# Kernel optimization log

Measured on AMD Instinct MI355X. Metric: run time of the kernel, lower is better.

Reference implementation:

```python
import math
import jax, jax.numpy as jnp
from jax import lax

D_MODEL = 1024
BATCH = 2
SEQ = 8192
DEPTH = 4

D_MIX = D_MODEL
POOL_WIDTH = 256
POOL_WINDOWS = (2, 4, 8, 16)
POOL_GROUP = POOL_WIDTH // len(POOL_WINDOWS)
NSA_HEADS = 8
HEAD_DIM = 64
NSA_WIDTH = NSA_HEADS * HEAD_DIM
NSA_KV_HEADS = 2
NSA_REP = NSA_HEADS // NSA_KV_HEADS
KV_WIDTH = NSA_KV_HEADS * HEAD_DIM
CMP_BLOCK = 32
CMP_STRIDE = 16
CMP_HIDDEN = 128
SLC_BLOCK = 64
SLC_TOP_N = 16
WINDOW = 512
Q_BLOCK = 128
ROPE_THETA = 10000.0
FORCE_BONUS = 1e4
NEG_INF = -1e30
SSM_WIDTH = 256
SSM_GROUP = 16
SSM_GROUPS = SSM_WIDTH // SSM_GROUP
SSM_STATE = 64
DT_MIN = 1e-3
DT_MAX = 1e-1
D_FF = 2816
LN_EPS = 1e-5
ALPHA = (2.0 * DEPTH) ** 0.25
BETA = (8.0 * DEPTH) ** -0.25
IN_COLS = POOL_WIDTH + NSA_WIDTH + 6 * KV_WIDTH + 3 * NSA_HEADS + SSM_WIDTH
SPLITS = (POOL_WIDTH,
          POOL_WIDTH + NSA_WIDTH,
          POOL_WIDTH + NSA_WIDTH + 6 * KV_WIDTH,
          POOL_WIDTH + NSA_WIDTH + 6 * KV_WIDTH + 3 * NSA_HEADS)


def layer_norm(x, g, b):
    xf = x.astype(jnp.float32)
    mu = jnp.mean(xf, axis=-1, keepdims=True)
    var = jnp.mean(jnp.square(xf - mu), axis=-1, keepdims=True)
    return ((xf - mu) * lax.rsqrt(var + LN_EPS) * g + b).astype(x.dtype)


def swiglu(x, w_in, w_out):
    gate, up = jnp.split(x @ w_in, 2, axis=-1)
    return (jax.nn.silu(gate) * up) @ w_out


def rope_tables(seq):
    inv = 1.0 / (ROPE_THETA ** (jnp.arange(0, HEAD_DIM, 2, dtype=jnp.float32) / HEAD_DIM))
    ang = jnp.arange(seq, dtype=jnp.float32)[:, None] * inv[None, :]
    return jnp.cos(ang), jnp.sin(ang)


def apply_rope(x, cos, sin):
    x1, x2 = jnp.split(x, 2, axis=-1)
    c = cos.astype(x.dtype)
    s = sin.astype(x.dtype)
    return jnp.concatenate([x1 * c - x2 * s, x2 * c + x1 * s], axis=-1)


def pool_mixer(u, w_pool, scale):
    bsz, seq, _ = u.shape
    uf = u.astype(jnp.float32)
    maxw = POOL_WINDOWS[-1]
    csum = jnp.pad(jnp.cumsum(uf, axis=1), ((0, 0), (maxw, 0), (0, 0)))
    t = jnp.arange(seq, dtype=jnp.float32)[None, :, None]
    outs = []
    for gidx, w in enumerate(POOL_WINDOWS):
        sl = slice(gidx * POOL_GROUP, (gidx + 1) * POOL_GROUP)
        tot = csum[:, maxw:, sl] - csum[:, maxw - w:maxw - w + seq, sl]
        outs.append(tot / jnp.minimum(t + 1.0, float(w)) - uf[..., sl])
    pooled = jnp.stack(outs, axis=2).astype(u.dtype)
    mixed = jnp.einsum('bsgc,gcd->bsgd', pooled, w_pool)
    return mixed.reshape(bsz, seq, POOL_WIDTH) * scale


def nsa_mixer(q, k_cmp, v_cmp, k_slc, v_slc, k_win, v_win, gates,
              pe_k, pe_v, ck_w1, ck_w2, cv_w1, cv_w2):
    bsz, _, seq, _ = q.shape
    n_cmp = (seq - CMP_BLOCK) // CMP_STRIDE + 1
    n_slc = seq // SLC_BLOCK
    n_sel = min(SLC_TOP_N, n_slc)
    n_qb = seq // Q_BLOCK
    scale = HEAD_DIM ** -0.5

    cidx = jnp.arange(n_cmp)[:, None] * CMP_STRIDE + jnp.arange(CMP_BLOCK)[None, :]
    cmp_start = cidx[:, 0]
    cmp_end = cidx[:, -1]

    def compress(k, pe, w1, w2):
        kb = (k[:, :, cidx] + pe).reshape(bsz, NSA_KV_HEADS, n_cmp, CMP_BLOCK * HEAD_DIM)
        return jax.nn.gelu(kb @ w1) @ w2

    kc = compress(k_cmp, pe_k, ck_w1, ck_w2)
    vc = compress(v_cmp, pe_v, cv_w1, cv_w2)

    slc_start = jnp.arange(n_slc) * SLC_BLOCK
    overlap = ((cmp_start[:, None] < slc_start[None, :] + SLC_BLOCK)
               & (cmp_end[:, None] >= slc_start[None, :])).astype(jnp.float32)

    ks_blocks = k_slc.reshape(bsz, NSA_KV_HEADS, n_slc, SLC_BLOCK, HEAD_DIM)
    vs_blocks = v_slc.reshape(bsz, NSA_KV_HEADS, n_slc, SLC_BLOCK, HEAD_DIM)
    pad = ((0, 0), (0, 0), (WINDOW, 0), (0, 0))
    kw_pad = jnp.pad(k_win, pad)
    vw_pad = jnp.pad(v_win, pad)
    bi = jnp.arange(bsz)[:, None, None, None]
    gi = jnp.arange(NSA_KV_HEADS)[None, :, None, None]
    blk_ids = jnp.arange(n_slc)
    in_blk = jnp.arange(SLC_BLOCK)
    win_off = jnp.arange(WINDOW + Q_BLOCK)

    def masked_softmax(s, mask):
        s = jnp.where(mask, s.astype(jnp.float32) * scale, NEG_INF)
        return jnp.where(mask, jax.nn.softmax(s, axis=-1), 0.0)

    def one_block(args):
        qb, gb, q0 = args
        tq = q0 + jnp.arange(Q_BLOCK)
        valid_c = cmp_end[None, :] <= tq[:, None]
        p_c = masked_softmax(jnp.einsum('bgrqd,bgcd->bgrqc', qb, kc), valid_c)
        o_cmp = jnp.einsum('bgrqc,bgcd->bgrqd', p_c.astype(vc.dtype), vc)
        imp = jnp.einsum('bgrqc,cj->bgqj', p_c, overlap)
        cur = tq // SLC_BLOCK
        forced = ((blk_ids[None, :] == 0) | (blk_ids[None, :] == cur[:, None])
                  | (blk_ids[None, :] == cur[:, None] - 1))
        imp = jnp.where(forced, imp + FORCE_BONUS, imp)
        imp = jnp.where(slc_start[None, :] <= tq[:, None], imp, NEG_INF)
        _, sel = lax.top_k(imp, n_sel)
        ks = ks_blocks[bi, gi, sel].reshape(bsz, NSA_KV_HEADS, Q_BLOCK, n_sel * SLC_BLOCK, HEAD_DIM)
        vs = vs_blocks[bi, gi, sel].reshape(bsz, NSA_KV_HEADS, Q_BLOCK, n_sel * SLC_BLOCK, HEAD_DIM)
        kpos = (sel[..., None] * SLC_BLOCK + in_blk).reshape(bsz, NSA_KV_HEADS, Q_BLOCK, n_sel * SLC_BLOCK)
        valid_s = (kpos <= tq[None, None, :, None])[:, :, None]
        p_s = masked_softmax(jnp.einsum('bgrqd,bgqkd->bgrqk', qb, ks), valid_s)
        o_slc = jnp.einsum('bgrqk,bgqkd->bgrqd', p_s.astype(vs.dtype), vs)
        kw = lax.dynamic_slice_in_dim(kw_pad, q0, WINDOW + Q_BLOCK, axis=2)
        vw = lax.dynamic_slice_in_dim(vw_pad, q0, WINDOW + Q_BLOCK, axis=2)
        kwpos = q0 - WINDOW + win_off
        dist = tq[:, None] - kwpos[None, :]
        valid_w = (dist >= 0) & (dist < WINDOW) & (kwpos[None, :] >= 0)
        p_w = masked_softmax(jnp.einsum('bgrqd,bgkd->bgrqk', qb, kw), valid_w)
        o_win = jnp.einsum('bgrqk,bgkd->bgrqd', p_w.astype(vw.dtype), vw)
        return gb[..., 0:1] * o_cmp + gb[..., 1:2] * o_slc + gb[..., 2:3] * o_win

    q_blocks = jnp.moveaxis(q.reshape(bsz, NSA_KV_HEADS, NSA_REP, n_qb, Q_BLOCK, HEAD_DIM), 3, 0)
    g_blocks = jnp.moveaxis(gates.reshape(bsz, NSA_KV_HEADS, NSA_REP, n_qb, Q_BLOCK, 3), 3, 0)
    starts = jnp.arange(n_qb, dtype=jnp.int32) * Q_BLOCK
    out = lax.map(one_block, (q_blocks, g_blocks, starts))
    out = jnp.moveaxis(out, 0, 3).reshape(bsz, NSA_HEADS, seq, HEAD_DIM)
    return out.transpose(0, 2, 1, 3).reshape(bsz, seq, NSA_WIDTH)


def s5_mixer(u, lam_re, lam_im, log_dt, b_re, b_im, c_re, c_im, d_skip, glu_w, glu_b):
    bsz, seq, _ = u.shape
    uf = u.astype(jnp.float32).reshape(bsz, seq, SSM_GROUPS, SSM_GROUP)
    dt = jnp.exp(log_dt.astype(jnp.float32))[:, None]
    lr = lam_re.astype(jnp.float32)
    li = lam_im.astype(jnp.float32)
    mag = jnp.exp(lr * dt)
    ar = mag * jnp.cos(li * dt)
    ai = mag * jnp.sin(li * dt)
    den = lr * lr + li * li
    fr = ((ar - 1.0) * lr + ai * li) / den
    fi = (ai * lr - (ar - 1.0) * li) / den
    br = b_re.astype(jnp.float32)
    bim = b_im.astype(jnp.float32)
    bbr = fr[..., None] * br - fi[..., None] * bim
    bbi = fr[..., None] * bim + fi[..., None] * br
    xr = jnp.einsum('bsgc,gpc->bsgp', uf, bbr)
    xi = jnp.einsum('bsgc,gpc->bsgp', uf, bbi)
    a_r = jnp.broadcast_to(ar, xr.shape)
    a_i = jnp.broadcast_to(ai, xr.shape)

    def combine(e1, e2):
        a1r, a1i, b1r, b1i = e1
        a2r, a2i, b2r, b2i = e2
        return (a2r * a1r - a2i * a1i, a2r * a1i + a2i * a1r,
                a2r * b1r - a2i * b1i + b2r, a2r * b1i + a2i * b1r + b2i)

    _, _, hr, hi = lax.associative_scan(combine, (a_r, a_i, xr, xi), axis=1)
    y = (jnp.einsum('bsgp,gcp->bsgc', hr, c_re.astype(jnp.float32))
         - jnp.einsum('bsgp,gcp->bsgc', hi, c_im.astype(jnp.float32))
         + d_skip.astype(jnp.float32) * uf)
    y = jax.nn.gelu(y.reshape(bsz, seq, SSM_WIDTH)).astype(u.dtype)
    return y * jax.nn.sigmoid(y @ glu_w + glu_b)


def hybrid_mixer(h, cos, sin, w_in, w_out, pool_w, pool_scale,
                 pe_k, pe_v, ck_w1, ck_w2, cv_w1, cv_w2,
                 lam_re, lam_im, log_dt, b_re, b_im, c_re, c_im, d_skip, glu_w, glu_b):
    bsz, seq, _ = h.shape
    z = h @ w_in
    u_pool, q, kv, g, u_ssm = jnp.split(z, SPLITS, axis=-1)
    q = apply_rope(q.reshape(bsz, seq, NSA_HEADS, HEAD_DIM).transpose(0, 2, 1, 3), cos, sin)
    kv = kv.reshape(bsz, seq, 6, NSA_KV_HEADS, HEAD_DIM).transpose(2, 0, 3, 1, 4)
    k_cmp = apply_rope(kv[0], cos, sin)
    k_slc = apply_rope(kv[2], cos, sin)
    k_win = apply_rope(kv[4], cos, sin)
    gates = jax.nn.sigmoid(g).reshape(bsz, seq, NSA_HEADS, 3).transpose(0, 2, 1, 3)
    o_pool = pool_mixer(u_pool, pool_w, pool_scale)
    o_nsa = nsa_mixer(q, k_cmp, kv[1], k_slc, kv[3], k_win, kv[5], gates,
                      pe_k, pe_v, ck_w1, ck_w2, cv_w1, cv_w2)
    o_ssm = s5_mixer(u_ssm, lam_re, lam_im, log_dt, b_re, b_im, c_re, c_im, d_skip, glu_w, glu_b)
    return jnp.concatenate([o_pool, o_nsa.astype(o_pool.dtype), o_ssm.astype(o_pool.dtype)], axis=-1) @ w_out


def setup_inputs(seed: int = 0) -> dict:
    key = jax.random.key(seed)
    ks = jax.random.split(key, 32)
    nrm = lambda k, shape, s: jax.random.normal(k, shape, jnp.float32) * s
# ... rest of the reference not shown
```

## Files before the change

### kernel.hip

```cpp
#include <hip/hip_runtime.h>
#include <hip/hip_cooperative_groups.h>
#include <stdint.h>
#include <type_traits>
#include <cstdio>
namespace cg = cooperative_groups;

#ifndef MULTI
#define MULTI 0
#endif

#define DEVI __device__ __forceinline__
#define TIDX tid_()
#define LAS __attribute__((address_space(3)))
typedef unsigned short bf16_t;
typedef short bf16x8 __attribute__((ext_vector_type(8)));
typedef short bf16x4 __attribute__((ext_vector_type(4)));
typedef float f32x4 __attribute__((ext_vector_type(4)));
typedef float f32x2v __attribute__((ext_vector_type(2)));
typedef unsigned u32x4 __attribute__((ext_vector_type(4)));
typedef unsigned u32x2 __attribute__((ext_vector_type(2)));

constexpr int T_ = 16384, S_ = 8192, D_ = 1024, DFF = 2816, NIN = 1920, NINSRC = 1816;
constexpr float ALPHA = 1.6817928305074290f;
constexpr float LOG2E = 1.4426950408889634f;
// ... 350 lines not shown
                }
        } else {
            f32x4 g4[4], b4[4];
#pragma unroll
            for (int ni = 0; ni < 4; ++ni) {
                const int col = tn * 128 + wc * 64 + ni * 16 + quad * 4;
                g4[ni] = *(const f32x4*)(lg + col) * ALPHA; b4[ni] = *(const f32x4*)(lb + col) * ALPHA;
            }
#pragma unroll
            for (int mi = 0; mi < 4; ++mi) {
                const int row = tm * 128 + wr * 64 + mi * 16 + l16;
                const f32x2v st = stats[row];
#pragma unroll
                for (int ni = 0; ni < 4; ++ni) {
                    const size_t idx = (size_t)row * D_ + tn * 128 + wc * 64 + ni * 16 + quad * 4;
                    const f32x4 rv = *(const f32x4*)(hbuf + idx);
                    *(f32x4*)(hbuf + idx) = ((rv - st[0]) * st[1]) * g4[ni] + b4[ni] + acc[mi][ni] * bscale;
                }
            }
        }
        tm = tm2; tn = tn2; have = have2;
    }
}

DEVI void phase_ln(const Params& p, int l, int which, bool last) {
    float* hbuf = (float*)(p.ws + OFF_H);
    bf16_t* hb = (bf16_t*)(p.ws + OFF_HB);
    float* dst = last ? p.out : hbuf;
    const float* g = p.ln_g + (size_t)(l * 3 + which) * D_;
    const float* b = p.ln_b + (size_t)(l * 3 + which) * D_;
    const int lane = TIDX & 63, wave = wave_();
    const int stride = gridDim.x * 4;
    int row = blockIdx.x * 4 + wave;
    f32x4 nx[4];
    if (row < T_) {
#pragma unroll
        for (int i = 0; i < 4; ++i) nx[i] = *(const f32x4*)(hbuf + (size_t)row * D_ + i * 256 + lane * 4);
    }
    for (; row < T_; row += stride) {
        f32x4 v[4];
#pragma unroll
        for (int i = 0; i < 4; ++i) v[i] = nx[i];
        const int rn = row + stride < T_ ? row + stride : row;
#pragma unroll
        for (int i = 0; i < 4; ++i) nx[i] = *(const f32x4*)(hbuf + (size_t)rn * D_ + i * 256 + lane * 4);
        float s = 0.f;
#pragma unroll
        for (int i = 0; i < 4; ++i) s += (v[i][0] + v[i][1]) + (v[i][2] + v[i][3]);
#pragma unroll
        for (int o = 32; o > 0; o >>= 1) s += __shfl_xor(s, o);
        const float mu = s * (1.0f / 1024.0f);
        float q = 0.f;
#pragma unroll
        for (int i = 0; i < 4; ++i) { const f32x4 d = v[i] - mu; q += (d[0] * d[0] + d[1] * d[1]) + (d[2] * d[2] + d[3] * d[3]); }
#pragma unroll
        for (int o = 32; o > 0; o >>= 1) q += __shfl_xor(q, o);
        const float rstd = rsqrtf(q * (1.0f / 1024.0f) + 1e-5f);
#pragma unroll
        for (int i = 0; i < 4; ++i) {
            const int c0 = i * 256 + lane * 4;
            const f32x4 gg = *(const f32x4*)(g + c0), bb = *(const f32x4*)(b + c0);
            const f32x4 o = (v[i] - mu) * rstd * gg + bb;
            if (last) *(f32x4*)(dst + (size_t)row * D_ + c0) = o;
            else { u32x2 pk; pk.x = pk_bf16(o[0], o[1]); pk.y = pk_bf16(o[2], o[3]); *(u32x2*)(hb + (size_t)row * D_ + c0) = pk; }
        }
        if (!last && lane == 0) ((f32x2v*)(p.ws + OFF_STATS))[row] = (f32x2v){mu, rstd};
    }
}

DEVI void phase_inproj(const Params& p, int l, bf16_t* smem) {
    unsigned char* ws = p.ws;
    const bf16_t* A = (const bf16_t*)(ws + OFF_HB);
    const bf16_t* Bt = (const bf16_t*)(ws + OFF_W + (size_t)l * SZ_LAYER + OL_WINT);
    const float* cosT = (const float*)(ws + OFF_COS);
    const float* sinT = (const float*)(ws + OFF_SIN);
    bf16_t* qo = (bf16_t*)(ws + OFF_Q);
    float* upool = (float*)(ws + OFF_UPOOL);
    float* ussm = (float*)(ws + OFF_USSM);
    float* gates = (float*)(ws + OFF_GATES);
    const int lane = TIDX & 63, wave = wave_(), wr = wave >> 1, wc = wave & 1, l16 = lane & 15, quad = lane >> 4;
    for (int it = 0;; ++it) {
        int tm, tn; if (!tile_map(it, 15, tm, tn)) break;
        f32x4 acc[4][4];
        const bf16_t* Ab = A + (size_t)tm * 128 * 1024;
        const int cb = tn * 128 + wc * 64;
        const int row0 = tm * 128 + wr * 64;
        if (tn == 9 || tn == 11) {
            gemm_tile<false>(acc, [&](int r) { return Ab + (size_t)r * 1024; }, 64, Bt + (size_t)tn * 128 * 1024, 1024, smem);
            const int g = ((cb - 768) >> 6) & 1;
            bf16_t* dst = (bf16_t*)(ws + (tn == 9 ? OFF_VSLCT : OFF_VWINT));
#pragma unroll
            for (int mi = 0; mi < 4; ++mi) {
                const int tok = row0 + mi * 16 + quad * 4, s = tok & (S_ - 1), b = tok >> 13;
                bf16_t* bp = dst + ((size_t)(b * 2 + g) * 128 + (s >> 6)) * 4096 + (((s >> 2) & 3) * 16 + ((s >> 4) & 3) * 4);
#pragma unroll
                for (int ni = 0; ni < 4; ++ni) {
                    u32x2 pk; pk.x = pk_bf16(acc[mi][ni][0], acc[mi][ni][1]); pk.y = pk_bf16(acc[mi][ni][2], acc[mi][ni][3]);
                    *(u32x2*)(bp + (ni * 16 + l16) * 64) = pk;
                }
            }
            continue;
        }
        gemm_tile<true>(acc, [&](int r) { return Ab + (size_t)r * 1024; }, 64, Bt + (size_t)tn * 128 * 1024, 1024, smem);
        if (cb < 256 || (cb >= 1536 && cb < 1792)) {
            float* dst = cb < 256 ? (upool + cb) : (ussm + (cb - 1536));
#pragma unroll
            for (int mi = 0; mi < 4; ++mi)
#pragma unroll
                for (int ni = 0; ni < 4; ++ni) *(f32x4*)(dst + (size_t)(row0 + mi * 16 + l16) * 256 + ni * 16 + quad * 4) = acc[mi][ni];
        } else if (cb < 1536) {
            const bool isq = cb < 768;
            const int kvi = isq ? -1 : (cb - 768) >> 7, g = isq ? 0 : ((cb - 768) >> 6) & 1;
#pragma unroll
            for (int mi = 0; mi < 4; ++mi) {
                const int tok = row0 + mi * 16 + l16, s = tok & (S_ - 1), b = tok >> 13;
                bf16_t* base;
                if (isq) base = qo + (size_t)tok * 512 + ((cb - 256) >> 6) * 64;
                else if (kvi == 0) base = (bf16_t*)(ws + OFF_KCMP) + (size_t)tok * 128 + g * 64;
                else if (kvi == 1) base = (bf16_t*)(ws + OFF_VCMP) + (size_t)tok * 128 + g * 64;
                else base = (bf16_t*)(ws + (kvi == 2 ? OFF_KSLC : OFF_KWIN)) + ((size_t)(b * 2 + g) * S_ + s) * 64;
                if (kvi == 1) {
#pragma unroll
                    for (int ni = 0; ni < 4; ++ni) {
                        u32x2 pk; pk.x = pk_bf16(acc[mi][ni][0], acc[mi][ni][1]); pk.y = pk_bf16(acc[mi][ni][2], acc[mi][ni][3]);
                        *(u32x2*)(base + ni * 16 + quad * 4) = pk;
                    }
                } else {
                    const float sc = isq ? 0.125f : 1.0f;
#pragma unroll
                    for (int ni = 0; ni < 2; ++ni) {
                        const int d0 = ni * 16 + quad * 4;
                        const f32x4 c4 = *(const f32x4*)(cosT + s * 32 + d0), s4 = *(const f32x4*)(sinT + s * 32 + d0);
                        const f32x4 x1 = acc[mi][ni], x2 = acc[mi][ni + 2];
                        const f32x4 o1 = (x1 * c4 - x2 * s4) * sc, o2 = (x2 * c4 + x1 * s4) * sc;
                        u32x2 p1, p2;
                        p1.x = pk_bf16(o1[0], o1[1]); p1.y = pk_bf16(o1[2], o1[3]);
                        p2.x = pk_bf16(o2[0], o2[1]); p2.y = pk_bf16(o2[2], o2[3]);
                        *(u32x2*)(base + d0) = p1;
                        *(u32x2*)(base + d0 + 32) = p2;
                    }
                }
            }
        } else if (cb == 1792) {
#pragma unroll
            for (int mi = 0; mi < 4; ++mi)
#pragma unroll
                for (int ni = 0; ni < 2; ++ni) {
                    const int c0 = ni * 16 + quad * 4;
                    if (c0 < 24) {
                        f32x4 gv;
#pragma unroll
                        for (int r = 0; r < 4; ++r) gv[r] = sigmoidf_(acc[mi][ni][r]);
                        *(f32x4*)(gates + (size_t)(row0 + mi * 16 + l16) * 24 + c0) = gv;
                    }
                }
        }
    }
}

DEVI void compress_partial(const Params& p, int l, int kv, int tmc, int ks, bf16_t* smem) {
    unsigned char* ws = p.ws;
    const bf16_t* src = (const bf16_t*)(ws + (kv ? OFF_VCMP : OFF_KCMP));
    const bf16_t* Bt = (const bf16_t*)(ws + OFF_W + (size_t)l * SZ_LAYER + (kv ? OL_CW1V : OL_CW1K)) + ks * 512;
    float* hp = (float*)(ws + OFF_HIDP) + ((size_t)(ks * 2 + kv) * 2048 + tmc * 128) * 128;
    const int tid = TIDX, lane = tid & 63, wave = wave_(), wr = wave >> 1, wc = wave & 1, l16 = lane & 15, quad = lane >> 4;
    f32x4 acc[4][4];
    gemm_tile<true>(acc, [&](int r) {
        const int row = tmc * 128 + r, bg = row >> 9, c = row & 511;
        return src + ((size_t)((bg >> 1) * S_ + c * 16 + ks * 8)) * 128 + (bg & 1) * 64; }, 128, Bt, 512, smem, 2048);
#pragma unroll
    for (int mi = 0; mi < 4; ++mi)
#pragma unroll
        for (int ni = 0; ni < 4; ++ni) *(f32x4*)(hp + (size_t)(wr * 64 + mi * 16 + l16) * 128 + wc * 64 + ni * 16 + quad * 4) = acc[mi][ni];
}

DEVI void compress_finish(const Params& p, int l, int kv, int t32, float* sm) {
    unsigned char* ws = p.ws;
    const float* bias = (const float*)(ws + OFF_CBIAS) + (l * 2 + kv) * 8 * 128;
    const float* w2 = (kv ? p.cv_w2 : p.ck_w2) + (size_t)l * 128 * 64;
    const float* hp = (const float*)(ws + OFF_HIDP) + ((size_t)kv * 2048 + t32 * 32) * 128;
    float* hid = sm;
    float* w2s = sm + 32 * 129 + 3;
    w2s = sm + 4160;
    const int tid = TIDX;
#pragma unroll
    for (int i = 0; i < 8; ++i) *(f32x4*)(w2s + (i * 256 + tid) * 4) = *(const f32x4*)(w2 + (i * 256 + tid) * 4);
#pragma unroll
    for (int i = 0; i < 4; ++i) {
        const int e = (i * 256 + tid) * 4, row = e >> 7, col = e & 127;
        f32x4 v = *(const f32x4*)(bias + col);
#pragma unroll
        for (int sl = 1; sl < 8; ++sl) v += *(const f32x4*)(bias + sl * 128 + col);
#pragma unroll
        for (int ks = 0; ks < 4; ++ks) v += *(const f32x4*)(hp + (size_t)ks * 2 * 2048 * 128 + (size_t)row * 128 + col);
#pragma unroll
        for (int r = 0; r < 4; ++r) hid[row * 129 + col + r] = gelu_tanh(v[r]);
    }
    __syncthreads();
    {
        const int d = tid & 63, rq = tid >> 6;
        float o[8];
#pragma unroll
        for (int i = 0; i < 8; ++i) o[i] = 0.f;
#pragma unroll 4
        for (int n = 0; n < 128; ++n) {
            const float w = w2s[n * 64 + d];
#pragma unroll
            for (int i = 0; i < 8; ++i) o[i] += hid[(rq * 8 + i) * 129 + n] * w;
        }
        if (!kv) {
            bf16_t* kc = (bf16_t*)(ws + OFF_KC);
#pragma unroll
            for (int i = 0; i < 8; ++i) kc[(size_t)(t32 * 32 + rq * 8 + i) * 64 + d] = f2bf(o[i]);
        } else {
            bf16_t* vct = (bf16_t*)(ws + OFF_VCT);
#pragma unroll
            for (int i = 0; i < 8; ++i) {
                const int row = t32 * 32 + rq * 8 + i, bg = row >> 9, c = row & 511;
                vct[((size_t)(bg * 8 + (c >> 6)) * 64 + d) * 64 + (((c >> 2) & 3) * 16 + ((c >> 4) & 3) * 4 + (c & 3))] = f2bf(o[i]);
            }
        }
    }
    __syncthreads();
}

DEVI void phase_m2b(const Params& p, int l, unsigned char* smem) {
    for (int item = blockIdx.x; item < 128; item += gridDim.x) compress_finish(p, l, item >> 6, item & 63, (float*)smem);
}

DEVI void pool_item(const Params& p, int l, int tp, int gi, float* sm) {
    unsigned char* ws = p.ws;
    const float* upool = (const float*)(ws + OFF_UPOOL);
    bf16_t* cat = (bf16_t*)(ws + OFF_CAT);
    float* ul = sm;
    bf16_t* pb = (bf16_t*)(sm + 80 * 64);
    bf16_t* wt = pb + 64 * 72;
    const int tid = TIDX, lane = tid & 63, wave = wave_(), l16 = lane & 15, quad = lane >> 4;
    const int tok0 = tp * 64, s0 = tok0 & (S_ - 1);
    const int w = 2 << gi;
#pragma unroll
    for (int i = 0; i < 5; ++i) {
        const int idx = i * 256 + tid, row = idx >> 4, c4 = (idx & 15) * 4;
        const int sidx = s0 - 16 + row;
        const f32x4 v = sidx >= 0 ? *(const f32x4*)(upool + (size_t)(tok0 - 16 + row) * 256 + gi * 64 + c4) : (f32x4){0.f, 0.f, 0.f, 0.f};
        *(f32x4*)(ul + row * 64 + c4) = v;
    }
    {
        const float* wp = p.pool_w + ((size_t)(l * 4 + gi) * 64) * 64;
#pragma unroll
        for (int i = 0; i < 4; ++i) {
            const int idx = i * 256 + tid, c = idx >> 4, d4 = (idx & 15) * 4;
            const f32x4 v = *(const f32x4*)(wp + c * 64 + d4);
#pragma unroll
            for (int e = 0; e < 4; ++e) wt[(d4 + e) * 72 + c] = f2bf(v[e]);
        }
    }
    __syncthreads();
    {
        const int c = tid & 63, t0 = (tid >> 6) * 16;
        float sum = 0.f;
        for (int k = 0; k < w; ++k) sum += ul[(16 + t0 - k) * 64 + c];
#pragma unroll 4
        for (int i = 0; i < 16; ++i) {
            const int t = t0 + i;
            if (i > 0) sum += ul[(16 + t) * 64 + c] - ul[(16 + t - w) * 64 + c];
            const int sq = s0 + t;
            const float div = (float)(sq + 1 < w ? sq + 1 : w);
            pb[t * 72 + c] = f2bf(sum / div - ul[(16 + t) * 64 + c]);
        }
    }
    __syncthreads();
    {
        f32x4 acc[4];
#pragma unroll
        for (int nt = 0; nt < 4; ++nt) acc[nt] = (f32x4){0.f, 0.f, 0.f, 0.f};
#pragma unroll
        for (int ks = 0; ks < 2; ++ks) {
            const bf16x8 af = *(const bf16x8*)(pb + (wave * 16 + l16) * 72 + ks * 32 + quad * 8);
#pragma unroll
            for (int nt = 0; nt < 4; ++nt) {
                const bf16x8 bfr = *(const bf16x8*)(wt + (nt * 16 + l16) * 72 + ks * 32 + quad * 8);
                acc[nt] = mfma16(bfr, af, acc[nt]);
            }
        }
        const float* sc = p.pool_scale + l * 256 + gi * 64;
        bf16_t* dst = cat + (size_t)(tok0 + wave * 16 + l16) * 1024 + gi * 64;
#pragma unroll
        for (int nt = 0; nt < 4; ++nt) {
            const f32x4 s4 = *(const f32x4*)(sc + nt * 16 + quad * 4);
            const f32x4 o = acc[nt] * s4;
            u32x2 pk; pk.x = pk_bf16(o[0], o[1]); pk.y = pk_bf16(o[2], o[3]);
            *(u32x2*)(dst + nt * 16 + quad * 4) = pk;
        }
    }
    __syncthreads();
}

DEVI void s5_load_u(const float* ussm, int tok0, int G, float* us, int lane) {
    const float* up = ussm + (size_t)(tok0 + lane) * 256 + G * 16;
#pragma unroll
    for (int i = 0; i < 4; ++i) *(f32x4*)(us + lane * 16 + i * 4) = *(const f32x4*)(up + i * 4);
}

DEVI void s5_pass_a(const Params& p, int l, int witem, float* wl) {
    unsigned char* ws = p.ws;
    const int lane = TIDX & 63;
    const int G = witem & 15, k = (witem >> 4) & 127, b = witem >> 11;
    const int sidx = (l * 16 + G) * 64 + lane;
    const float4 a4 = ((const float4*)(ws + OFF_S5A))[sidx];
    f32x2v bb2[16];
    const float* bb = (const float*)(ws + OFF_S5B) + (size_t)sidx * 32;
#pragma unroll
    for (int i = 0; i < 4; ++i) {
        const f32x4 t = *(const f32x4*)(bb + i * 4);
        const f32x4 u = *(const f32x4*)(bb + 16 + i * 4);
#pragma unroll
        for (int e = 0; e < 4; ++e) bb2[i * 4 + e] = (f32x2v){t[e], u[e]};
    }
    float* us = wl;
    s5_load_u((const float*)(ws + OFF_USSM), b * S_ + k * 64, G, us, lane);
    __builtin_amdgcn_fence(__ATOMIC_RELEASE, "wavefront");
    __builtin_amdgcn_wave_barrier();
    __builtin_amdgcn_fence(__ATOMIC_ACQUIRE, "wavefront");
    float hr = 0.f, hi = 0.f;
    for (int t = 0; t < 64; ++t) {
        f32x2v xa = (f32x2v){0.f, 0.f}, xb = (f32x2v){0.f, 0.f};
#pragma unroll
        for (int i = 0; i < 4; ++i) {
            const f32x4 u = *(const f32x4*)(us + t * 16 + i * 4);
            xa += bb2[i * 4] * u[0]; xb += bb2[i * 4 + 1] * u[1]; xa += bb2[i * 4 + 2] * u[2]; xb += bb2[i * 4 + 3] * u[3];
        }
        const float xr = xa[0] + xb[0], xi = xa[1] + xb[1];
        const float nr = a4.x * hr - a4.y * hi + xr, ni = a4.x * hi + a4.y * hr + xi;
        hr = nr; hi = ni;
    }
    float2* E = (float2*)(ws + OFF_E);
    E[((size_t)(b * 128 + k) * 16 + G) * 64 + lane] = make_float2(hr, hi);
    __builtin_amdgcn_wave_barrier();
}

DEVI void phase_m2(const Params& p, int l, unsigned char* smem) {
    constexpr int NCMP = 128, NPOOL = 1024, NS5 = 1024;
    for (int item = blockIdx.x; item < NCMP + NPOOL + NS5; item += gridDim.x) {
        __syncthreads();
        if (item < NCMP) compress_partial(p, l, (item >> 4) & 1, item & 15, item >> 5, (bf16_t*)smem);
        else if (item < NCMP + NPOOL) { const int it = item - NCMP; pool_item(p, l, it >> 2, it & 3, (float*)smem); }
        else { const int it = item - NCMP - NPOOL; const int wv = wave_(); s5_pass_a(p, l, it * 4 + wv, (float*)(smem + wv * 16384)); }
    }
}

DEVI void s5_pass_b(const Params& p, int l, int witem, unsigned char* wlraw) {
    unsigned char* ws = p.ws;
    const int lane = TIDX & 63, l16 = lane & 15, quad = lane >> 4;
    const int G = witem & 15, k = (witem >> 4) & 127, b = witem >> 11;
    const int sidx = (l * 16 + G) * 64 + lane;
    const float4 a4 = ((const float4*)(ws + OFF_S5A))[sidx];
    f32x2v bb2[16];
    const float* bb = (const float*)(ws + OFF_S5B) + (size_t)sidx * 32;
#pragma unroll
    for (int i = 0; i < 4; ++i) {
        const f32x4 t = *(const f32x4*)(bb + i * 4);
        const f32x4 u = *(const f32x4*)(bb + 16 + i * 4);
#pragma unroll
        for (int e = 0; e < 4; ++e) bb2[i * 4 + e] = (f32x2v){t[e], u[e]};
    }
    float* us = (float*)wlraw;
    bf16_t* Hs = (bf16_t*)(wlraw + 4096);
    const int tok0 = b * S_ + k * 64;
    s5_load_u((const float*)(ws + OFF_USSM), tok0, G, us, lane);
    float hr = 0.f, hi = 0.f;
    {
        const float2* E = (const float2*)(ws + OFF_E) + ((size_t)(b * 128) * 16 + G) * 64 + lane;
#pragma unroll 8
        for (int kk = 0; kk < k; ++kk) {
            const float2 e = E[(size_t)kk * 16 * 64];
            const float nr = a4.z * hr - a4.w * hi + e.x, ni = a4.z * hi + a4.w * hr + e.y;
            hr = nr; hi = ni;
        }
    }
    bf16x8 cf[4];
    {
        const float* cre = p.c_re + ((size_t)(l * 16 + G) * 16 + l16) * 64 + quad * 8;
        const float* cim = p.c_im + ((size_t)(l * 16 + G) * 16 + l16) * 64 + quad * 8;
#pragma unroll
        for (int ks = 0; ks < 4; ++ks) {
            const float* sp = (ks < 2 ? cre : cim) + (ks & 1) * 32;
            const float sg = ks < 2 ? 1.f : -1.f;
            const float4 a = *(const float4*)sp, c = *(const float4*)(sp + 4);
            union { bf16x8 v; unsigned u[4]; } cv;
            cv.u[0] = pk_bf16(sg * a.x, sg * a.y); cv.u[1] = pk_bf16(sg * a.z, sg * a.w); cv.u[2] = pk_bf16(sg * c.x, sg * c.y); cv.u[3] = pk_bf16(sg * c.z, sg * c.w);
            cf[ks] = cv.v;
        }
    }
    const float dsk = p.ssm_d[(l * 16 + G) * 16 + l16];
    bf16_t* yg = (bf16_t*)(ws + OFF_YG);
    __builtin_amdgcn_fence(__ATOMIC_RELEASE, "wavefront");
    __builtin_amdgcn_wave_barrier();
    __builtin_amdgcn_fence(__ATOMIC_ACQUIRE, "wavefront");
    for (int half = 0; half < 2; ++half) {
        for (int tt = 0; tt < 32; ++tt) {
            const int t = half * 32 + tt;
            f32x2v xa = (f32x2v){0.f, 0.f}, xb = (f32x2v){0.f, 0.f};
#pragma unroll
            for (int i = 0; i < 4; ++i) {
                const f32x4 u = *(const f32x4*)(us + t * 16 + i * 4);
                xa += bb2[i * 4] * u[0]; xb += bb2[i * 4 + 1] * u[1]; xa += bb2[i * 4 + 2] * u[2]; xb += bb2[i * 4 + 3] * u[3];
            }
            const float xr = xa[0] + xb[0], xi = xa[1] + xb[1];
            const float nr = a4.x * hr - a4.y * hi + xr, ni = a4.x * hi + a4.y * hr + xi;
            hr = nr; hi = ni;
            Hs[tt * 136 + lane] = f2bf(hr);
            Hs[tt * 136 + 64 + lane] = f2bf(hi);
        }
        __builtin_amdgcn_fence(__ATOMIC_RELEASE, "wavefront");
        __builtin_amdgcn_wave_barrier();
        __builtin_amdgcn_fence(__ATOMIC_ACQUIRE, "wavefront");
        f32x4 y[2];
#pragma unroll
        for (int mt = 0; mt < 2; ++mt) {
            y[mt] = (f32x4){0.f, 0.f, 0.f, 0.f};
#pragma unroll
            for (int ks = 0; ks < 4; ++ks) {
                const bf16x8 hf = *(const bf16x8*)(Hs + (mt * 16 + l16) * 136 + ks * 32 + quad * 8);
                y[mt] = mfma16(hf, cf[ks], y[mt]);
            }
        }
#pragma unroll
        for (int mt = 0; mt < 2; ++mt)
#pragma unroll
            for (int r = 0; r < 4; ++r) {
                const int t = half * 32 + mt * 16 + quad * 4 + r;
                const float yy = y[mt][r] + dsk * us[t * 16 + l16];
                yg[(size_t)(tok0 + t) * 256 + G * 16 + l16] = f2bf(gelu_tanh(yy));
            }
        __builtin_amdgcn_fence(__ATOMIC_RELEASE, "wavefront");
        __builtin_amdgcn_wave_barrier();
        __builtin_amdgcn_fence(__ATOMIC_ACQUIRE, "wavefront");
    }
}

constexpr int AT_ROW = 72;
constexpr int AT_TILE = 64 * AT_ROW;
DEVI void attn_item(const Params& p, int bg, int t0, unsigned char* smem) {
    unsigned char* ws = p.ws;
    const int tid = TIDX, lane = tid & 63, wave = wave_(), l16 = lane & 15, quad = lane >> 4;
    const int b = bg >> 1, g = bg & 1, r = l16 & 3;
    float* imp = (float*)(smem + 32768) + wave * 2096;
    float* impe = imp + 1024;
    unsigned* selw = (unsigned*)(imp + 2048);
    unsigned* anyw = selw + 32;
    int tq[2];
    tq[0] = t0 + wave * 8 + (l16 >> 2); tq[1] = tq[0] + 4;
    bf16x8 qf[2][2];
    float g_cmp[2], g_slc[2], g_win[2];
#pragma unroll
    for (int ct = 0; ct < 2; ++ct) {
        const size_t tok = (size_t)b * S_ + tq[ct];
        const bf16_t* qp = (const bf16_t*)(ws + OFF_Q) + tok * 512 + (g * 4 + r) * 64 + quad * 8;
        qf[ct][0] = *(const bf16x8*)qp; qf[ct][1] = *(const bf16x8*)(qp + 32);
        const float* gp = (const float*)(ws + OFF_GATES) + tok * 24 + (g * 4 + r) * 3;
        g_cmp[ct] = gp[0]; g_slc[ct] = gp[1]; g_win[ct] = gp[2];
    }
#pragma unroll
    for (int i = 0; i < 32; ++i) imp[i * 64 + lane] = 0.f;
    const bf16_t* kc = (const bf16_t*)(ws + OFF_KC) + (size_t)bg * 512 * 64;
    const bf16_t* vct = (const bf16_t*)(ws + OFF_VCT) + (size_t)bg * 8 * 4096;
    const bf16_t* ksl = (const bf16_t*)(ws + OFF_KSLC) + (size_t)bg * S_ * 64;
    const bf16_t* vsl = (const bf16_t*)(ws + OFF_VSLCT) + (size_t)bg * 128 * 4096;
    const bf16_t* kwn = (const bf16_t*)(ws + OFF_KWIN) + (size_t)bg * S_ * 64;
    const bf16_t* vwn = (const bf16_t*)(ws + OFF_VWINT) + (size_t)bg * 128 * 4096;
    const int tmax = t0 + 31;
    const int ncb = tmax >= 31 ? (((tmax - 31) >> 4) >> 6) + 1 : 0;
    const int cur = t0 >> 6;
    const int nsl = cur + 1;
    const int jlo = (t0 - 511 > 0 ? t0 - 511 : 0) >> 6;
    const int nwn = cur - jlo + 1;
    const int n1 = ncb, n2 = 2 * ncb, n3 = n2 + nsl, ntot = n3 + nwn;
    auto tile_ptrs = [&](int n, const bf16_t*& kp, const bf16_t*& vp) {
        if (n < n2) { const int c = n < n1 ? n : n - n1; kp = kc + (size_t)c * 4096; vp = vct + (size_t)c * 4096; }
        else if (n < n3) { const int j = n - n2; kp = ksl + (size_t)j * 4096; vp = vsl + (size_t)j * 4096; }
        else { const int j = jlo + (n - n3); kp = kwn + (size_t)j * 4096; vp = vwn + (size_t)j * 4096; }
    };
    unsigned gv0, gv1;
    {
        const int R0 = tid >> 3, R1 = 32 + (tid >> 3);
        gv0 = (unsigned)(R0 * 128 + (((tid & 7) ^ ((R0 >> 1) & 7)) * 16));
        gv1 = (unsigned)(R1 * 128 + (((tid & 7) ^ ((R1 >> 1) & 7)) * 16));
    }
    const unsigned alds0 = (unsigned)(size_t)((LAS unsigned char*)smem) + (unsigned)wave * 1024u;
    {
        const bf16_t *kp, *vp; tile_ptrs(0, kp, vp);
        glds_tile4(gv0, gv1, kp, vp, __builtin_amdgcn_readfirstlane(alds0));
    }
    const int rsw = l16 >> 1;
    f32x4 outacc[2][4], o[2][4];
    float m[2], lsum[2], invl[2];
    f32x4 lacc[2];
    const bf16x8 ones8 = __builtin_bit_cast(bf16x8, (u32x4){0x3f803f80u, 0x3f803f80u, 0x3f803f80u, 0x3f803f80u});
#pragma unroll
    for (int ct = 0; ct < 2; ++ct) {
        m[ct] = NEGBIG; lsum[ct] = 0.f; invl[ct] = 0.f; lacc[ct] = (f32x4){0.f, 0.f, 0.f, 0.f};
#pragma unroll
        for (int i = 0; i < 4; ++i) { outacc[ct][i] = (f32x4){0.f, 0.f, 0.f, 0.f}; o[ct][i] = (f32x4){0.f, 0.f, 0.f, 0.f}; }
    }
    const float NINF = -__builtin_inff();
    auto finalize = [&](const float (&gate)[2], bool normalise) {
#pragma unroll
        for (int ct = 0; ct < 2; ++ct) {
            float sc = gate[ct];
            if (normalise) { const float l = lacc[ct][0]; sc = l > 0.f ? gate[ct] / l : 0.f; }
#pragma unroll
            for (int i = 0; i < 4; ++i) { outacc[ct][i] += o[ct][i] * sc; o[ct][i] = (f32x4){0.f, 0.f, 0.f, 0.f}; }
            m[ct] = NEGBIG; lsum[ct] = 0.f; lacc[ct] = (f32x4){0.f, 0.f, 0.f, 0.f};
        }
    };
    auto trans = [&](const int n) {
        if (n == n1 && n1 > 0) {
#pragma unroll
            for (int ct = 0; ct < 2; ++ct) { float l = lsum[ct]; l += __shfl_xor(l, 16); l += __shfl_xor(l, 32); invl[ct] = l > 0.f ? 1.0f / l : 0.f; }
        }
        if (n == n2) {
            if (n1 > 0) finalize(g_cmp, false);
            else { m[0] = m[1] = NEGBIG; lsum[0] = lsum[1] = 0.f; }
            __builtin_amdgcn_fence(__ATOMIC_RELEASE, "wavefront");
            __builtin_amdgcn_wave_barrier();
            __builtin_amdgcn_fence(__ATOMIC_ACQUIRE, "wavefront");
            const int q8 = lane >> 3, jb = (lane & 7) * 16;
            const int tqq = t0 + wave * 8 + q8;
            float v[16];
#pragma unroll
            for (int i4 = 0; i4 < 4; ++i4) {
                const f32x4 x = *(const f32x4*)(imp + q8 * 128 + jb + i4 * 4);
                const int jm = jb + i4 * 4 - 1;
                const float ep = jm >= 0 ? impe[q8 * 128 + jm] : 0.f;
                const f32x4 ex = (f32x4){ep, impe[q8 * 128 + jm + 1], impe[q8 * 128 + jm + 2], impe[q8 * 128 + jm + 3]};
#pragma unroll
                for (int e = 0; e < 4; ++e) {
                    const int j = jb + i4 * 4 + e;
                    float iv = x[e] + ex[e];
                    const bool forced = (j == 0) || (j == cur) || (j == cur - 1);
                    if (forced) iv += 1e4f;
                    if (64 * j > tqq) iv = NEGBIG;
                    v[i4 * 4 + e] = iv;
                }
            }
            unsigned selbits = 0;
#pragma unroll 1
            for (int round = 0; round < 16; ++round) {
                float bv = v[0]; int bi = 0;
#pragma unroll
                for (int i = 1; i < 16; ++i) { const bool gt = v[i] > bv; bv = gt ? v[i] : bv; bi = gt ? i : bi; }
                int gi = jb + bi;
#define TOPK_STEP(CTRL) { \
                    const float ov = __int_as_float(__builtin_amdgcn_update_dpp(0, __float_as_int(bv), (CTRL), 0xf, 0xf, false)); \
                    const int oi = __builtin_amdgcn_update_dpp(0, gi, (CTRL), 0xf, 0xf, false); \
                    const bool take = (ov > bv) || (ov == bv && oi < gi); \
                    bv = take ? ov : bv; gi = take ? oi : gi; }
                TOPK_STEP(0xB1)
                TOPK_STEP(0x4E)
                TOPK_STEP(0x141)
#undef TOPK_STEP
                const bool mine = (gi >> 4) == (lane & 7);
                const int li = gi & 15;
                if (mine && bv > -1e29f) selbits |= 1u << li;
#pragma unroll
                for (int i = 0; i < 16; ++i) v[i] = (mine && i == li) ? NINF : v[i];
            }
            unsigned wv = selbits << ((lane & 1) * 16);
            wv |= __shfl_xor(wv, 1);
            if ((lane & 1) == 0) selw[q8 * 4 + ((lane & 7) >> 1)] = wv;
            __builtin_amdgcn_fence(__ATOMIC_RELEASE, "wavefront");
            __builtin_amdgcn_wave_barrier();
            __builtin_amdgcn_fence(__ATOMIC_ACQUIRE, "wavefront");
#pragma unroll
            for (int ct = 0; ct < 2; ++ct)
#pragma unroll
                for (int w = 0; w < 4; ++w) {
                    const unsigned a = selw[(ct * 4 + 0) * 4 + w] | selw[(ct * 4 + 1) * 4 + w] | selw[(ct * 4 + 2) * 4 + w] | selw[(ct * 4 + 3) * 4 + w];
                    if (lane == 0) anyw[ct * 4 + w] = a;
                }
            __builtin_amdgcn_fence(__ATOMIC_RELEASE, "wavefront");
            __builtin_amdgcn_wave_barrier();
            __builtin_amdgcn_fence(__ATOMIC_ACQUIRE, "wavefront");
        }
        if (n == n3) finalize(g_slc, true);
    };
    auto body = [&](auto kc, const int n) {
        constexpr int KIND = decltype(kc)::value;
        asm volatile("s_waitcnt vmcnt(0)\n\ts_barrier" ::: "memory");
        if (n + 1 < ntot) {
            const bf16_t *kp, *vp; tile_ptrs(n + 1, kp, vp);
            glds_tile4(gv0, gv1, kp, vp, __builtin_amdgcn_readfirstlane(alds0 + ((n + 1) & 1) * 16384));
        }
        const unsigned char* cK = smem + (n & 1) * 16384;
        const unsigned char* cV = cK + 8192;
        constexpr bool is_p1 = KIND == 0, is_p2 = KIND == 1, is_slc = KIND == 2 || KIND == 4;
        const int jt = is_slc ? n - n2 : jlo + (n - n3);
        const bool elem = KIND == 3 || (is_slc && jt == cur);
        const int wlim = is_slc ? 0x40000000 : 512;
        const int c0 = (is_p1 ? n : n - n1) * 64;
        bool any_act = true;
        if (is_slc && !elem) {
            const unsigned aw = __builtin_amdgcn_readfirstlane(anyw[jt >> 5] | anyw[4 + (jt >> 5)]);
            any_act = (aw >> (jt & 31)) & 1u;
        }
        if (any_act) {
            f32x4 s[2][4];
            {
                bf16x8 k0[4], k1[4];
#pragma unroll
                for (int mt = 0; mt < 4; ++mt) {
                    k0[mt] = *(const bf16x8*)(cK + (mt * 16 + l16) * 128 + ((quad ^ rsw) * 16));
                    k1[mt] = *(const bf16x8*)(cK + (mt * 16 + l16) * 128 + (((4 + quad) ^ rsw) * 16));
                }
#pragma unroll
                for (int mt = 0; mt < 4; ++mt)
#pragma unroll
                    for (int ct = 0; ct < 2; ++ct) s[ct][mt] = mfma16(k0[mt], qf[ct][0], (f32x4){0.f, 0.f, 0.f, 0.f});
#pragma unroll
                for (int mt = 0; mt < 4; ++mt)
#pragma unroll
                    for (int ct = 0; ct < 2; ++ct) s[ct][mt] = mfma16(k1[mt], qf[ct][1], s[ct][mt]);
            }
            if (is_p1) {
                float bm[2];
#pragma unroll
                for (int ct = 0; ct < 2; ++ct) {
                    bm[ct] = NINF;
#pragma unroll
                    for (int mt = 0; mt < 4; ++mt)
#pragma unroll
                        for (int rr = 0; rr < 4; ++rr) {
                            const int c = c0 + mt * 16 + quad * 4 + rr;
                            const float x = (16 * c + 31 <= tq[ct]) ? s[ct][mt][rr] * LOG2E : NINF;
                            s[ct][mt][rr] = x; bm[ct] = fmaxf(bm[ct], x);
                        }
                }
#pragma unroll
                for (int ct = 0; ct < 2; ++ct) bm[ct] = fmaxf(bm[ct], __shfl_xor(bm[ct], 16));
#pragma unroll
                for (int ct = 0; ct < 2; ++ct) bm[ct] = fmaxf(bm[ct], __shfl_xor(bm[ct], 32));
#pragma unroll
                for (int ct = 0; ct < 2; ++ct) {
                    const float mn = fmaxf(m[ct], bm[ct]);
                    float ls = 0.f;
#pragma unroll
                    for (int mt = 0; mt < 4; ++mt)
#pragma unroll
                        for (int rr = 0; rr < 4; ++rr) ls += fast_exp2(s[ct][mt][rr] - mn);
                    lsum[ct] = lsum[ct] * fast_exp2(m[ct] - mn) + ls;
                    m[ct] = mn;
                }
            } else {
                if (is_p2) {
#pragma unroll
                    for (int ct = 0; ct < 2; ++ct) {
                        const int q8 = ct * 4 + (l16 >> 2);
#pragma unroll
                        for (int mt = 0; mt < 4; ++mt) {
#pragma unroll
                            for (int rr = 0; rr < 4; ++rr) {
                                const int c = c0 + mt * 16 + quad * 4 + rr;
                                s[ct][mt][rr] = (16 * c + 31 <= tq[ct]) ? fast_exp2(s[ct][mt][rr] * LOG2E - m[ct]) * invl[ct] : 0.f;
                            }
                            float gs = (s[ct][mt][0] + s[ct][mt][1]) + (s[ct][mt][2] + s[ct][mt][3]);
                            float es = s[ct][mt][3];
                            gs += __int_as_float(__builtin_amdgcn_update_dpp(0, __float_as_int(gs), 0xB1, 0xf, 0xf, false));
                            gs += __int_as_float(__builtin_amdgcn_update_dpp(0, __float_as_int(gs), 0x4E, 0xf, 0xf, false));
                            es += __int_as_float(__builtin_amdgcn_update_dpp(0, __float_as_int(es), 0xB1, 0xf, 0xf, false));
                            es += __int_as_float(__builtin_amdgcn_update_dpp(0, __float_as_int(es), 0x4E, 0xf, 0xf, false));
                            if (r == 0) {
                                const int j = (c0 >> 2) + mt * 4 + quad;
                                imp[q8 * 128 + j] = gs;
                                impe[q8 * 128 + j] = es;
                            }
                        }
                    }
                } else {
                    float bias[2], mr[2], mn[2], ls[2];
#pragma unroll
                    for (int ct = 0; ct < 2; ++ct) {
                        bias[ct] = 0.f; ls[ct] = 0.f; (void)ls[ct];
                        if (is_slc) {
                            const int q8 = ct * 4 + (l16 >> 2);
                            const unsigned w = selw[q8 * 4 + (jt >> 5)];
                            bias[ct] = ((w >> (jt & 31)) & 1u) ? 0.f : NINF;
                        }
                    }
                    if (elem) {
#pragma unroll
                        for (int ct = 0; ct < 2; ++ct) {
                            mr[ct] = NINF;
#pragma unroll
                            for (int mt = 0; mt < 4; ++mt)
#pragma unroll
                                for (int rr = 0; rr < 4; ++rr) {
                                    float x = __builtin_fmaf(s[ct][mt][rr], LOG2E, bias[ct]);
                                    const int dist = tq[ct] - (jt * 64 + mt * 16 + quad * 4 + rr);
                                    x = (dist >= 0 && dist < wlim) ? x : NINF;
                                    s[ct][mt][rr] = x; mr[ct] = fmaxf(mr[ct], x);
                                }
                        }
#pragma unroll
                        for (int ct = 0; ct < 2; ++ct) mr[ct] = fmaxf(mr[ct], __shfl_xor(mr[ct], 16));
#pragma unroll
                        for (int ct = 0; ct < 2; ++ct) mr[ct] = fmaxf(mr[ct], __shfl_xor(mr[ct], 32));
                        bool need = false;
#pragma unroll
                        for (int ct = 0; ct < 2; ++ct) need = need || (fmaxf(m[ct], mr[ct]) - m[ct] > 8.0f);
                        const bool resc = __builtin_amdgcn_ballot_w64(need) != 0;
#pragma unroll
// ... 293 lines not shown
```

Measured before the change: 5.669 ms.

## Compute S5 input projection B·u with MFMA instead of per-step scalar FMAs

```diff
diff --git a/kernel.hip b/kernel.hip
--- a/kernel.hip
+++ b/kernel.hip
@@ -676,37 +676,67 @@
     for (int i = 0; i < 4; ++i) *(f32x4*)(us + lane * 16 + i * 4) = *(const f32x4*)(up + i * 4);
 }
 
+DEVI void s5_bfrags(const Params& p, int l, int G, bf16x8 (&bf)[8]) {
+    const int lane = TIDX & 63, l16 = lane & 15, quad = lane >> 4;
+    const float* S5B = (const float*)(p.ws + OFF_S5B);
+#pragma unroll
+    for (int nt = 0; nt < 8; ++nt) {
+        const int n = nt * 16 + l16, pp = n & 63, im = n >> 6;
+        const float* src = S5B + ((size_t)(l * 16 + G) * 64 + pp) * 32 + im * 16 + (quad & 1) * 8;
+        const f32x4 a = *(const f32x4*)src, c = *(const f32x4*)(src + 4);
+        u32x4 v = (u32x4){pk_bf16(a[0], a[1]), pk_bf16(a[2], a[3]), pk_bf16(c[0], c[1]), pk_bf16(c[2], c[3])};
+        if (quad >= 2) v = (u32x4){0u, 0u, 0u, 0u};
+        bf[nt] = __builtin_bit_cast(bf16x8, v);
+    }
+}
+DEVI void s5_x_half(const float* us, bf16_t* XH, const bf16x8 (&bf)[8], int half) {
+    const int lane = TIDX & 63, l16 = lane & 15, quad = lane >> 4;
+#pragma unroll
+    for (int mt = 0; mt < 2; ++mt) {
+        const float* up = us + (half * 32 + mt * 16 + l16) * 16 + (quad & 1) * 8;
+        const f32x4 a = *(const f32x4*)up, c = *(const f32x4*)(up + 4);
+        u32x4 v = (u32x4){pk_bf16(a[0], a[1]), pk_bf16(a[2], a[3]), pk_bf16(c[0], c[1]), pk_bf16(c[2], c[3])};
+        if (quad >= 2) v = (u32x4){0u, 0u, 0u, 0u};
+        const bf16x8 af = __builtin_bit_cast(bf16x8, v);
+#pragma unroll
+        for (int nt = 0; nt < 8; ++nt) {
+            const f32x4 acc = mfma16(af, bf[nt], (f32x4){0.f, 0.f, 0.f, 0.f});
+#pragma unroll
+            for (int r = 0; r < 4; ++r) XH[(mt * 16 + quad * 4 + r) * 136 + nt * 16 + l16] = f2bf(acc[r]);
+        }
+    }
+}
+DEVI float bf2f(bf16_t v) { return __uint_as_float((unsigned)v << 16); }
+
 DEVI void s5_pass_a(const Params& p, int l, int witem, float* wl) {
     unsigned char* ws = p.ws;
     const int lane = TIDX & 63;
     const int G = witem & 15, k = (witem >> 4) & 127, b = witem >> 11;
     const int sidx = (l * 16 + G) * 64 + lane;
     const float4 a4 = ((const float4*)(ws + OFF_S5A))[sidx];
-    f32x2v bb2[16];
-    const float* bb = (const float*)(ws + OFF_S5B) + (size_t)sidx * 32;
-#pragma unroll
-    for (int i = 0; i < 4; ++i) {
-        const f32x4 t = *(const f32x4*)(bb + i * 4);
-        const f32x4 u = *(const f32x4*)(bb + 16 + i * 4);
-#pragma unroll
-        for (int e = 0; e < 4; ++e) bb2[i * 4 + e] = (f32x2v){t[e], u[e]};
-    }
+    bf16x8 bfr[8];
+    s5_bfrags(p, l, G, bfr);
     float* us = wl;
     s5_load_u((const float*)(ws + OFF_USSM), b * S_ + k * 64, G, us, lane);
     __builtin_amdgcn_fence(__ATOMIC_RELEASE, "wavefront");
     __builtin_amdgcn_wave_barrier();
     __builtin_amdgcn_fence(__ATOMIC_ACQUIRE, "wavefront");
+    bf16_t* XH = (bf16_t*)(wl + 1024);
     float hr = 0.f, hi = 0.f;
-    for (int t = 0; t < 64; ++t) {
-        f32x2v xa = (f32x2v){0.f, 0.f}, xb = (f32x2v){0.f, 0.f};
-#pragma unroll
-        for (int i = 0; i < 4; ++i) {
-            const f32x4 u = *(const f32x4*)(us + t * 16 + i * 4);
-            xa += bb2[i * 4] * u[0]; xb += bb2[i * 4 + 1] * u[1]; xa += bb2[i * 4 + 2] * u[2]; xb += bb2[i * 4 + 3] * u[3];
-        }
-        const float xr = xa[0] + xb[0], xi = xa[1] + xb[1];
-        const float nr = a4.x * hr - a4.y * hi + xr, ni = a4.x * hi + a4.y * hr + xi;
-        hr = nr; hi = ni;
+    for (int half = 0; half < 2; ++half) {
+        s5_x_half(us, XH, bfr, half);
+        __builtin_amdgcn_fence(__ATOMIC_RELEASE, "wavefront");
+        __builtin_amdgcn_wave_barrier();
+        __builtin_amdgcn_fence(__ATOMIC_ACQUIRE, "wavefront");
+#pragma unroll 4
+        for (int tt = 0; tt < 32; ++tt) {
+            const float xr = bf2f(XH[tt * 136 + lane]), xi = bf2f(XH[tt * 136 + 64 + lane]);
+            const float nr = a4.x * hr - a4.y * hi + xr, ni = a4.x * hi + a4.y * hr + xi;
+            hr = nr; hi = ni;
+        }
+        __builtin_amdgcn_fence(__ATOMIC_RELEASE, "wavefront");
+        __builtin_amdgcn_wave_barrier();
+        __builtin_amdgcn_fence(__ATOMIC_ACQUIRE, "wavefront");
     }
     float2* E = (float2*)(ws + OFF_E);
     E[((size_t)(b * 128 + k) * 16 + G) * 64 + lane] = make_float2(hr, hi);
@@ -729,15 +759,8 @@
     const int G = witem & 15, k = (witem >> 4) & 127, b = witem >> 11;
     const int sidx = (l * 16 + G) * 64 + lane;
     const float4 a4 = ((const float4*)(ws + OFF_S5A))[sidx];
-    f32x2v bb2[16];
-    const float* bb = (const float*)(ws + OFF_S5B) + (size_t)sidx * 32;
-#pragma unroll
-    for (int i = 0; i < 4; ++i) {
-        const f32x4 t = *(const f32x4*)(bb + i * 4);
-        const f32x4 u = *(const f32x4*)(bb + 16 + i * 4);
-#pragma unroll
-        for (int e = 0; e < 4; ++e) bb2[i * 4 + e] = (f32x2v){t[e], u[e]};
-    }
+    bf16x8 bfr[8];
+    s5_bfrags(p, l, G, bfr);
     float* us = (float*)wlraw;
     bf16_t* Hs = (bf16_t*)(wlraw + 4096);
     const int tok0 = b * S_ + k * 64;
@@ -772,15 +795,13 @@
     __builtin_amdgcn_wave_barrier();
     __builtin_amdgcn_fence(__ATOMIC_ACQUIRE, "wavefront");
     for (int half = 0; half < 2; ++half) {
+        s5_x_half(us, Hs, bfr, half);
+        __builtin_amdgcn_fence(__ATOMIC_RELEASE, "wavefront");
+        __builtin_amdgcn_wave_barrier();
+        __builtin_amdgcn_fence(__ATOMIC_ACQUIRE, "wavefront");
+#pragma unroll 4
         for (int tt = 0; tt < 32; ++tt) {
-            const int t = half * 32 + tt;
-            f32x2v xa = (f32x2v){0.f, 0.f}, xb = (f32x2v){0.f, 0.f};
-#pragma unroll
-            for (int i = 0; i < 4; ++i) {
-                const f32x4 u = *(const f32x4*)(us + t * 16 + i * 4);
-                xa += bb2[i * 4] * u[0]; xb += bb2[i * 4 + 1] * u[1]; xa += bb2[i * 4 + 2] * u[2]; xb += bb2[i * 4 + 3] * u[3];
-            }
-            const float xr = xa[0] + xb[0], xi = xa[1] + xb[1];
+            const float xr = bf2f(Hs[tt * 136 + lane]), xi = bf2f(Hs[tt * 136 + 64 + lane]);
             const float nr = a4.x * hr - a4.y * hi + xr, ni = a4.x * hi + a4.y * hr + xi;
             hr = nr; hi = ni;
             Hs[tt * 136 + lane] = f2bf(hr);
```

After: 5.600 ms. Within noise of the previous version (-1.2%).
